# Performance work log

Hardware: AMD Instinct MI355X
Metric: run time of the kernel (lower is better)

The kernel has to match this reference:

```python
"""Hybrid decoder trunk: DEPTH layers of a Griffin-style parallel-branch hybrid block.

Each layer:
  h = RMSNorm(x)
  z = h @ W_in   (single combined projection; columns partitioned among all branches and the branch gates)
  branch A: chunked causal gMLP spatial gating (chunks of 128, 4 channel groups, lower-triangular 128x128 W_s)
  branch B: conv(4) -> RG-LRU (block-diagonal gates, a_t = sigmoid(L)^(8 r_t)) times GeLU gate branch
  branch C: sliding-window (128) GQA with QK-norm, partial rotary (first 16 of 64 dims, theta 5e5), per-head sinks
  branch D: 4-head cross-attention into 256 memory tokens (QK-norm, no rotary)
  each branch -> D_MODEL via its block of W_branch; merged as sum_b sigmoid(gate_b(h)) * p_b; then W_out; residual add
  x = x + W2 relu(W1 RMSNorm(x))^2   (squared-ReLU MLP, hidden 4*D_MODEL)

Inputs: x (BATCH, SEQ, D_MODEL), mem (BATCH, 256, D_MODEL), per-layer weights stacked on a leading DEPTH axis.
Output: (BATCH, SEQ, D_MODEL).
"""
import jax, jax.numpy as jnp
from jax import lax
import numpy as np

D_MODEL = 1024
BATCH = 2
SEQ = 8192
DEPTH = 4

N_MEM = 256
EPS = 1e-6
N_BRANCH = 4
BRANCH_W = D_MODEL // 2
GM_W = BRANCH_W
GM_GROUPS = 4
GM_CHUNK = 128
LRU_W = BRANCH_W
LRU_BLOCKS = 8
LRU_CONV = 4
LRU_C = 8.0
HEAD_DIM = 64
SWA_HEADS = BRANCH_W // HEAD_DIM
SWA_KV = 2
WINDOW = 128
ROPE_THETA = 500000.0
ROT_DIM = HEAD_DIM // 4
XA_HEADS = 4
XA_DIM = BRANCH_W // XA_HEADS
D_FF = 4 * D_MODEL

IN_SIZES = [2 * GM_W, 2 * LRU_W, SWA_HEADS * HEAD_DIM, SWA_KV * HEAD_DIM, SWA_KV * HEAD_DIM,
            XA_HEADS * XA_DIM, N_BRANCH * D_MODEL]
D_IN = sum(IN_SIZES)
IN_SPLITS = [int(v) for v in np.cumsum(IN_SIZES)[:-1]]


def rmsnorm(x, g):
    xf = x.astype(jnp.float32)
    y = xf * lax.rsqrt(jnp.mean(xf * xf, axis=-1, keepdims=True) + EPS)
    return (y * g.astype(jnp.float32)).astype(x.dtype)


def rope_tables(seq):
    pos = jnp.arange(seq, dtype=jnp.float32)
    inv = ROPE_THETA ** (-jnp.arange(0, ROT_DIM, 2, dtype=jnp.float32) / ROT_DIM)
    ang = pos[:, None] * inv[None, :]
    return jnp.cos(ang), jnp.sin(ang)


def partial_rope(x, cos, sin):
    xf = x.astype(jnp.float32)
    half = ROT_DIM // 2
    x1, x2, xp = xf[..., :half], xf[..., half:ROT_DIM], xf[..., ROT_DIM:]
    c = cos[None, :, None, :]
    s = sin[None, :, None, :]
    out = jnp.concatenate([x1 * c - x2 * s, x2 * c + x1 * s, xp], axis=-1)
    return out.astype(x.dtype)


def gmlp_branch(z, v_gain, ws, bs):
    B, S, _ = z.shape
    z = jax.nn.gelu(z)
    u, v = jnp.split(z, 2, axis=-1)
    v = rmsnorm(v, v_gain)
    nc = S // GM_CHUNK
    v = v.reshape(B, nc, GM_CHUNK, GM_GROUPS, GM_W // GM_GROUPS)
    causal = jnp.tril(jnp.ones((GM_CHUNK, GM_CHUNK), dtype=bool))
    w = jnp.where(causal[None], ws, jnp.zeros_like(ws))
    s = jnp.einsum('gts,bnsgc->bntgc', w, v) + bs.T[:, :, None]
    return u * s.reshape(B, S, GM_W)


def rglru_branch(z, conv_w, conv_b, wr, br, wi, bi, lam):
    B, S, _ = z.shape
    xb, gb = jnp.split(z, 2, axis=-1)
    xp = jnp.pad(xb, ((0, 0), (LRU_CONV - 1, 0), (0, 0)))
    xc = conv_b + xp[:, 0:S] * conv_w[0]
    for k in range(1, LRU_CONV):
        xc = xc + xp[:, k:k + S] * conv_w[k]
    xh = xc.reshape(B, S, LRU_BLOCKS, LRU_W // LRU_BLOCKS)
    r_gate = jax.nn.sigmoid(jnp.einsum('bshi,hij->bshj', xh, wr).reshape(B, S, LRU_W) + br)
    i_gate = jax.nn.sigmoid(jnp.einsum('bshi,hij->bshj', xh, wi).reshape(B, S, LRU_W) + bi)
    log_a = -LRU_C * r_gate.astype(jnp.float32) * jax.nn.softplus(-lam.astype(jnp.float32))
    a = jnp.exp(log_a)
    mult = jnp.sqrt(-jnp.expm1(2.0 * log_a))
    b_in = xc.astype(jnp.float32) * i_gate.astype(jnp.float32) * mult

    def combine(lhs, rhs):
        a1, b1 = lhs
        a2, b2 = rhs
        return a1 * a2, a2 * b1 + b2

    _, h = lax.associative_scan(combine, (a, b_in), axis=1)
    return jax.nn.gelu(gb) * h.astype(gb.dtype)


def swa_branch(q, k, v, q_gain, k_gain, sinks, cos, sin):
    B, S, _ = q.shape
    G = SWA_HEADS // SWA_KV
    nb = S // WINDOW
    q = partial_rope(rmsnorm(q.reshape(B, S, SWA_HEADS, HEAD_DIM), q_gain), cos, sin)
    k = partial_rope(rmsnorm(k.reshape(B, S, SWA_KV, HEAD_DIM), k_gain), cos, sin)
    v = v.reshape(B, S, SWA_KV, HEAD_DIM)
    qb = q.reshape(B, nb, WINDOW, SWA_KV, G, HEAD_DIM)
    kb = k.reshape(B, nb, WINDOW, SWA_KV, HEAD_DIM)
    vb = v.reshape(B, nb, WINDOW, SWA_KV, HEAD_DIM)
    pad = ((0, 0), (1, 0), (0, 0), (0, 0), (0, 0))
    kk = jnp.concatenate([jnp.pad(kb, pad)[:, :-1], kb], axis=2)
    vv = jnp.concatenate([jnp.pad(vb, pad)[:, :-1], vb], axis=2)
    scores = jnp.einsum('bnikgd,bnjkd->bnkgij', qb, kk).astype(jnp.float32) * (HEAD_DIM ** -0.5)
    qi = jnp.arange(WINDOW)[:, None]
    kj = jnp.arange(2 * WINDOW)[None, :]
    diff = qi + WINDOW - kj
    band = (diff >= 0) & (diff < WINDOW)
    first_ok = (jnp.arange(nb)[:, None, None] > 0) | (kj[None] >= WINDOW)
    valid = band[None] & first_ok
    scores = jnp.where(valid[None, :, None, None], scores, -jnp.inf)
    sink = sinks.astype(jnp.float32).reshape(SWA_KV, G)[None, None, :, :, None, None]
    m = jnp.maximum(jnp.max(scores, axis=-1, keepdims=True), sink)
    p = jnp.exp(scores - m)
    p = p / (jnp.sum(p, axis=-1, keepdims=True) + jnp.exp(sink - m))
    o = jnp.einsum('bnkgij,bnjkd->bnikgd', p.astype(vv.dtype), vv)
    return o.reshape(B, S, SWA_HEADS * HEAD_DIM)


def cross_branch(q, mem_n, w_kv, q_gain, k_gain):
    B, S, _ = q.shape
    M = mem_n.shape[1]
    q = rmsnorm(q.reshape(B, S, XA_HEADS, XA_DIM), q_gain)
    k, v = jnp.split(mem_n @ w_kv, 2, axis=-1)
    k = rmsnorm(k.reshape(B, M, XA_HEADS, XA_DIM), k_gain)
    v = v.reshape(B, M, XA_HEADS, XA_DIM)
    s = jnp.einsum('bshd,bmhd->bhsm', q, k).astype(jnp.float32) * (XA_DIM ** -0.5)
    p = jax.nn.softmax(s, axis=-1)
    o = jnp.einsum('bhsm,bmhd->bshd', p.astype(v.dtype), v)
    return o.reshape(B, S, XA_HEADS * XA_DIM)


def setup_inputs(seed: int = 0) -> dict:
    key = jax.random.key(seed)
    ks = jax.random.split(key, 32)
    f32 = jnp.float32
    nrm = lambda k, shape, scale: jax.random.normal(k, shape, f32) * scale
    gain = lambda k, shape: 1.0 + 0.01 * jax.random.normal(k, shape, f32)
    L = DEPTH
    a_c = jax.random.uniform(ks[12], (L, LRU_W), f32, 0.9, 0.999)
    a0 = a_c ** (1.0 / LRU_C)
    lam = jnp.log(a0) - jnp.log1p(-a0)
    return {
        "x": nrm(ks[0], (BATCH, SEQ, D_MODEL), 1.0),
        "mem": nrm(ks[1], (BATCH, N_MEM, D_MODEL), 1.0),
        "norm_mix": gain(ks[2], (L, D_MODEL)),
        "norm_mem": gain(ks[3], (L, D_MODEL)),
        "norm_mlp": gain(ks[4], (L, D_MODEL)),
        "w_in": nrm(ks[5], (L, D_MODEL, D_IN), D_MODEL ** -0.5),
        "b_gate": nrm(ks[6], (L, N_BRANCH, D_MODEL), 0.01),
        "gm_v_gain": gain(ks[7], (L, GM_W)),
        "gm_ws": nrm(ks[8], (L, GM_GROUPS, GM_CHUNK, GM_CHUNK), GM_CHUNK ** -0.5),
        "gm_bs": gain(ks[9], (L, GM_GROUPS, GM_CHUNK)),
        "lru_conv_w": nrm(ks[10], (L, LRU_CONV, LRU_W), LRU_CONV ** -0.5),
        "lru_conv_b": nrm(ks[11], (L, LRU_W), 0.01),
        "lru_wr": nrm(ks[13], (L, LRU_BLOCKS, LRU_W // LRU_BLOCKS, LRU_W // LRU_BLOCKS), (LRU_W // LRU_BLOCKS) ** -0.5),
        "lru_br": nrm(ks[14], (L, LRU_W), 0.01),
        "lru_wi": nrm(ks[15], (L, LRU_BLOCKS, LRU_W // LRU_BLOCKS, LRU_W // LRU_BLOCKS), (LRU_W // LRU_BLOCKS) ** -0.5),
        "lru_bi": nrm(ks[16], (L, LRU_W), 0.01),
        "lru_lambda": lam,
        "swa_q_gain": gain(ks[17], (L, HEAD_DIM)),
        "swa_k_gain": gain(ks[18], (L, HEAD_DIM)),
        "swa_sinks": nrm(ks[19], (L, SWA_HEADS), 0.5),
        "w_mem_kv": nrm(ks[20], (L, D_MODEL, 2 * XA_HEADS * XA_DIM), D_MODEL ** -0.5),
        "xa_q_gain": gain(ks[21], (L, XA_DIM)),
        "xa_k_gain": gain(ks[22], (L, XA_DIM)),
        "w_branch": nrm(ks[23], (L, N_BRANCH, BRANCH_W, D_MODEL), BRANCH_W ** -0.5),
        "w_out": nrm(ks[24], (L, D_MODEL, D_MODEL), D_MODEL ** -0.5),
        "w_ff1": nrm(ks[25], (L, D_MODEL, D_FF), D_MODEL ** -0.5),
        "w_ff2": nrm(ks[26], (L, D_FF, D_MODEL), D_FF ** -0.5),
    }


def reference(x, mem, norm_mix, norm_mem, norm_mlp, w_in, b_gate, gm_v_gain, gm_ws, gm_bs,
              lru_conv_w, lru_conv_b, lru_wr, lru_br, lru_wi, lru_bi, lru_lambda,
              swa_q_gain, swa_k_gain, swa_sinks, w_mem_kv, xa_q_gain, xa_k_gain,
              w_branch, w_out, w_ff1, w_ff2):
    B, S, D = x.shape
    cos, sin = rope_tables(S)
    for l in range(DEPTH):
        h = rmsnorm(x, norm_mix[l])
        z = h @ w_in[l]
        z_gm, z_lru, q_s, k_s, v_s, q_x, z_gate = jnp.split(z, IN_SPLITS, axis=-1)
        mem_n = rmsnorm(mem, norm_mem[l])
        o_gm = gmlp_branch(z_gm, gm_v_gain[l], gm_ws[l], gm_bs[l])
        o_lru = rglru_branch(z_lru, lru_conv_w[l], lru_conv_b[l], lru_wr[l], lru_br[l],
                             lru_wi[l], lru_bi[l], lru_lambda[l])
        o_swa = swa_branch(q_s, k_s, v_s, swa_q_gain[l], swa_k_gain[l], swa_sinks[l], cos, sin)
        o_xa = cross_branch(q_x, mem_n, w_mem_kv[l], xa_q_gain[l], xa_k_gain[l])
        o = jnp.stack([o_gm, o_lru, o_swa, o_xa], axis=2)
        p = jnp.einsum('bsnc,ncd->bsnd', o, w_branch[l])
        g = jax.nn.sigmoid(z_gate.reshape(B, S, N_BRANCH, D) + b_gate[l])
        x = x + jnp.sum(g * p, axis=2) @ w_out[l]
        h = rmsnorm(x, norm_mlp[l])
        x = x + jnp.square(jax.nn.relu(h @ w_ff1[l])) @ w_ff2[l]
    return x
```

## Files before the change

kernel.hip:

```cpp
#include <hip/hip_runtime.h>
#include <hip/hip_cooperative_groups.h>
#include <cstdio>
#include <cstdint>
namespace cg = cooperative_groups;

#define LAS __attribute__((address_space(3)))
#define GAS __attribute__((address_space(1)))
typedef unsigned short bf16_t;
typedef short bf16x8 __attribute__((ext_vector_type(8)));
typedef float f32x4 __attribute__((ext_vector_type(4)));
typedef unsigned u32x4 __attribute__((ext_vector_type(4)));
typedef unsigned u32x2 __attribute__((ext_vector_type(2)));

constexpr int M = 16384, D = 1024, DIN = 7424, NZA = 3328, NZG = 4096, FF = 4096, DEPTH = 4, NO = 2048;
constexpr float EPS = 1e-6f;
constexpr size_t MiB = 1u << 20;
constexpr size_t WS_CTL = 0, CTL_ZERO_BYTES = 64 * 1024;
constexpr size_t WS_WIN = 2 * MiB, WS_WBR = 17 * MiB, WS_WOUT = 21 * MiB, WS_WFF1 = 23 * MiB, WS_WFF2 = 31 * MiB, WS_WKV = 39 * MiB;
constexpr size_t WS_MEMN = 47 * MiB, WS_MEMKV = 48 * MiB, WS_SSQ = 52 * MiB, WS_CARRY = 53 * MiB, WS_XB = 54 * MiB;
constexpr size_t WS_ZA = 86 * MiB, WS_S = 86 * MiB, WS_MB = 150 * MiB, WS_ZG = 190 * MiB, WS_O = 318 * MiB, WS_LY = 382 * MiB, WS_LP = 414 * MiB, WS_MEMK = 446 * MiB, WS_MEMVT = 448 * MiB, WS_SPL = 450 * MiB, WS_END = 451 * MiB;
static_assert(WS_ZA + (size_t)M * NZA * 2 <= WS_ZG && WS_MB + (size_t)M * D * 2 <= WS_ZG && WS_WIN + (size_t)DIN * D * 2 <= WS_WBR, "ws map");

constexpr int LDS_BYTES = 147456, MISC_OFF = LDS_BYTES - 256;

// ... 43 lines not shown
    __device__ size_t aoff(const Unit& u) const { return (size_t)u.pm * t.as + (size_t)u.b * 1024; }
    __device__ size_t boff(const Unit& u) const { return (size_t)u.pn * t.bs + (size_t)u.b * 1024; }
};
struct SchedKV {
    int c;
    __device__ bool next(int i, Unit& u) const { if (i > 0 || c >= 32) return false; u.b = c >> 3; u.pm = (c & 7) >> 2; u.pn = c & 3; return true; }
    __device__ size_t aoff(const Unit& u) const { return (size_t)u.pm * 256 * 1024 * 2; }
    __device__ size_t boff(const Unit& u) const { return ((size_t)u.b * 1024 + (size_t)u.pn * 256) * 1024 * 2; }
};

struct EpiZ {
    static constexpr bool PERM = true, KEEPS = false;
    bf16_t* za; bf16_t* zg; const float* ssq; const float* bgate;
    __device__ __forceinline__ void operator()(const f32x4 (&acc)[2][2][4][2], const Unit& u, int wr, int wc, int fr, int fq) const {
        const int row0 = u.pm * BM + wr * 64 + fr, pn = u.pn;
        bf16_t* base; int ldc, colt, mode;
        if (pn < 13) { base = za; ldc = NZA; colt = pn * 256; mode = (pn < 4 || pn == 6 || pn == 7) ? 1 : 0; }
        else { base = zg; ldc = NZG; colt = (pn - 13) * 256; mode = 2; }
        const int col0 = colt + wc * 32 + 8 * fq;
        f32x4 bv[2][2];
#pragma unroll
        for (int bj = 0; bj < 2; ++bj)
#pragma unroll
            for (int n = 0; n < 2; ++n) bv[bj][n] = (mode == 2) ? *(const f32x4*)(bgate + col0 + bj * HALF + 4 * n) : (f32x4){0.f, 0.f, 0.f, 0.f};
#pragma unroll
        for (int ai = 0; ai < 2; ++ai) {
            float rsm[4];
#pragma unroll
            for (int m = 0; m < 4; ++m) rsm[m] = row_rstd(ssq, row0 + ai * HALF + m * 16);
            asm volatile("" ::: "memory");
#pragma unroll
            for (int m = 0; m < 4; ++m) {
                const int row = row0 + ai * HALF + m * 16; const float rs = rsm[m];
                bf16_t* rowp = base + (size_t)row * ldc + col0;
#pragma unroll
                for (int bj = 0; bj < 2; ++bj) {
                    f32x4 v0 = acc[ai][bj][m][0] * rs, v1 = acc[ai][bj][m][1] * rs;
                    if (mode == 1) {
#pragma unroll
                        for (int e = 0; e < 4; ++e) { v0[e] = gelu_t(v0[e]); v1[e] = gelu_t(v1[e]); }
                    } else if (mode == 2) {
                        v0 = v0 + bv[bj][0]; v1 = v1 + bv[bj][1];
#pragma unroll
                        for (int e = 0; e < 4; ++e) { v0[e] = sigmoid_f(v0[e]); v1[e] = sigmoid_f(v1[e]); }
                    }
                    u32x4 w; w.x = cvt_pk_bf16(v0[0], v0[1]); w.y = cvt_pk_bf16(v0[2], v0[3]); w.z = cvt_pk_bf16(v1[0], v1[1]); w.w = cvt_pk_bf16(v1[2], v1[3]);
                    *(u32x4*)(rowp + bj * HALF) = w;
                }
            }
            asm volatile("" ::: "memory");
        }
    }
};
struct EpiFF1 {
    static constexpr bool PERM = true, KEEPS = false;
    bf16_t* f; const float* ssq;
    __device__ __forceinline__ void operator()(const f32x4 (&acc)[2][2][4][2], const Unit& u, int wr, int wc, int fr, int fq) const {
        const int row0 = u.pm * BM + wr * 64 + fr, col0 = u.pn * BM + wc * 32 + 8 * fq;
#pragma unroll
        for (int ai = 0; ai < 2; ++ai) {
            float rsm[4];
#pragma unroll
            for (int m = 0; m < 4; ++m) rsm[m] = row_rstd(ssq, row0 + ai * HALF + m * 16);
            asm volatile("" ::: "memory");
#pragma unroll
            for (int m = 0; m < 4; ++m) {
                const int row = row0 + ai * HALF + m * 16; const float rs = rsm[m];
                bf16_t* rowp = f + (size_t)row * FF + col0;
#pragma unroll
                for (int bj = 0; bj < 2; ++bj) {
                    f32x4 v0 = acc[ai][bj][m][0] * rs, v1 = acc[ai][bj][m][1] * rs;
#pragma unroll
                    for (int e = 0; e < 4; ++e) { const float a = fmaxf(v0[e], 0.f), b = fmaxf(v1[e], 0.f); v0[e] = a * a; v1[e] = b * b; }
                    u32x4 w; w.x = cvt_pk_bf16(v0[0], v0[1]); w.y = cvt_pk_bf16(v0[2], v0[3]); w.z = cvt_pk_bf16(v1[0], v1[1]); w.w = cvt_pk_bf16(v1[2], v1[3]);
                    *(u32x4*)(rowp + bj * HALF) = w;
                }
            }
            asm volatile("" ::: "memory");
        }
    }
};
struct EpiRes {
    static constexpr bool PERM = true, KEEPS = false;
    float* x; bf16_t* xb; float* ssq;
    __device__ __forceinline__ void operator()(const f32x4 (&acc)[2][2][4][2], const Unit& u, int wr, int wc, int fr, int fq) const {
        const int row0 = u.pm * BM + wr * 64 + fr, col0 = u.pn * BM + wc * 32 + 8 * fq;
#pragma unroll
        for (int ai = 0; ai < 2; ++ai) {
            f32x4 xo[4][2][2];
#pragma unroll
            for (int m = 0; m < 4; ++m)
#pragma unroll
                for (int bj = 0; bj < 2; ++bj) { const float* xp = x + (size_t)(row0 + ai * HALF + m * 16) * D + col0 + bj * HALF; xo[m][bj][0] = *(const f32x4*)xp; xo[m][bj][1] = *(const f32x4*)(xp + 4); }
            asm volatile("" ::: "memory");
#pragma unroll
            for (int m = 0; m < 4; ++m) {
                const int row = row0 + ai * HALF + m * 16; float ss = 0.f;
#pragma unroll
                for (int bj = 0; bj < 2; ++bj) {
                    float* xp = x + (size_t)row * D + col0 + bj * HALF;
                    const f32x4 v0 = xo[m][bj][0] + acc[ai][bj][m][0], v1 = xo[m][bj][1] + acc[ai][bj][m][1];
                    *(f32x4*)xp = v0; *(f32x4*)(xp + 4) = v1;
                    ss += (v0[0] * v0[0] + v0[1] * v0[1]) + (v0[2] * v0[2] + v0[3] * v0[3]) + (v1[0] * v1[0] + v1[1] * v1[1]) + (v1[2] * v1[2] + v1[3] * v1[3]);
                    u32x4 w; w.x = cvt_pk_bf16(v0[0], v0[1]); w.y = cvt_pk_bf16(v0[2], v0[3]); w.z = cvt_pk_bf16(v1[0], v1[1]); w.w = cvt_pk_bf16(v1[2], v1[3]);
                    *(u32x4*)(xb + (size_t)row * D + col0 + bj * HALF) = w;
                }
                ss += __shfl_xor(ss, 16); ss += __shfl_xor(ss, 32);
                if (fq == 0) ssq[(size_t)row * 16 + u.pn * 4 + wc] = ss;
            }
            asm volatile("" ::: "memory");
        }
    }
};
struct EpiMerge {
    static constexpr bool PERM = true, KEEPS = true;
    const bf16_t* zg; bf16_t* mb;
    __device__ __forceinline__ bool merge(f32x4 (&acc)[2][2][4][2], const Unit& u, int wr, int wc, int fr, int fq) const {
        const int row0 = u.pm * BM + wr * 64 + fr, col0 = u.pn * BM + wc * 32 + 8 * fq, b = u.b, bn = b < 3 ? b + 1 : b;
#pragma unroll
        for (int ai = 0; ai < 2; ++ai) {
            u32x4 ga[4][2], gb[4][2];
#pragma unroll
            for (int m = 0; m < 4; ++m)
#pragma unroll
                for (int bj = 0; bj < 2; ++bj) { const bf16_t* gp = zg + (size_t)(row0 + ai * HALF + m * 16) * NZG + col0 + bj * HALF; ga[m][bj] = *(const u32x4*)(gp + b * 1024); gb[m][bj] = *(const u32x4*)(gp + bn * 1024); }
            asm volatile("" ::: "memory");
#pragma unroll
            for (int m = 0; m < 4; ++m) {
                const int row = row0 + ai * HALF + m * 16;
#pragma unroll
                for (int bj = 0; bj < 2; ++bj) {
                    const int col = col0 + bj * HALF;
                    float g[8]; UNPACK8(ga[m][bj], g, 0);
#pragma unroll
                    for (int e = 0; e < 8; ++e) g[e] = fmaxf(g[e], 1e-20f);
                    if (b < 3) {
                        float h[8]; UNPACK8(gb[m][bj], h, 0);
#pragma unroll
                        for (int e = 0; e < 8; ++e) g[e] *= __builtin_amdgcn_rcpf(fmaxf(h[e], 1e-20f));
                    }
#pragma unroll
                    for (int e = 0; e < 4; ++e) { acc[ai][bj][m][0][e] *= g[e]; acc[ai][bj][m][1][e] *= g[4 + e]; }
                    if (b == 3) { const f32x4 v0 = acc[ai][bj][m][0], v1 = acc[ai][bj][m][1];
                        u32x4 w; w.x = cvt_pk_bf16(v0[0], v0[1]); w.y = cvt_pk_bf16(v0[2], v0[3]); w.z = cvt_pk_bf16(v1[0], v1[1]); w.w = cvt_pk_bf16(v1[2], v1[3]);
                        *(u32x4*)(mb + (size_t)row * D + col) = w; }
                }
            }
            asm volatile("" ::: "memory");
        }
        return b < 3;
    }
};
struct EpiKV {
    static constexpr bool PERM = true, KEEPS = false;
    bf16_t* out;
    __device__ __forceinline__ void operator()(const f32x4 (&acc)[2][2][4][2], const Unit& u, int wr, int wc, int fr, int fq) const {
        const int row0 = u.pm * BM + wr * 64 + fr, col0 = u.pn * BM + wc * 32 + 8 * fq;
        bf16_t* base = out + (size_t)u.b * 512 * 1024;
#pragma unroll
        for (int ai = 0; ai < 2; ++ai)
#pragma unroll
            for (int m = 0; m < 4; ++m) {
                const int row = row0 + ai * HALF + m * 16;
#pragma unroll
                for (int bj = 0; bj < 2; ++bj) {
                    const f32x4 v0 = acc[ai][bj][m][0], v1 = acc[ai][bj][m][1];
                    u32x4 w; w.x = cvt_pk_bf16(v0[0], v0[1]); w.y = cvt_pk_bf16(v0[2], v0[3]); w.z = cvt_pk_bf16(v1[0], v1[1]); w.w = cvt_pk_bf16(v1[2], v1[3]);
                    *(u32x4*)(base + (size_t)row * 1024 + col0 + bj * HALF) = w;
                }
            }
    }
};

template <class Epi, class Sched, bool ALIGN_EPI, int LDA, int LDB, int KK>
__device__ __forceinline__ void gemm_phase(LAS unsigned char* lds, const Gemm g, const Sched& S, const Epi& E) {
    const int tid = opaque_tid(), wid = __builtin_amdgcn_readfirstlane(tid >> 6), lane = tid & 63, wr = wid >> 2, wc = wid & 3, fr = lane & 15, fq = lane >> 4;
    constexpr int nt = KK / BK;
    unsigned voffA[2], voffB[2];
#pragma unroll
    for (int i = 0; i < 2; ++i) { int R, C; stage_rc(tid * 16 + i * 8192, R, C); const int Rb = Epi::PERM ? ((R & ~31) + perm32(R & 31)) : R;
        voffA[i] = (unsigned)(R * LDA + C) * 2u; voffB[i] = (unsigned)(Rb * LDB + C) * 2u; }
    constexpr size_t kstep = (size_t)(BK * 2);
    constexpr size_t hstepA = (size_t)HALF * LDA * 2, hstepB = (size_t)HALF * LDB * 2;
// ... 37 lines not shown
        for (int t = 0; t < nt; t += 2) {
            const bool last = (t == nt - 2);
            const char* a1 = cA + (size_t)(t + 1) * kstep;
            const char* a2 = last ? nA : cA + (size_t)(t + 2) * kstep; const char* b2 = last ? nB : cB + (size_t)(t + 2) * kstep;
            const char* a3 = a2 + kstep; const char* b3 = b2 + kstep;
            PG8_LDB(B0, 0, 0); PG8_LDB(B1, 0, 1); PG8_SCHED; PG8_LDA(At, 0, 0); PG8_STAGE(PG8_SA(1, 1), a1 + hstepA, voffA);
            PG8_WAIT_V(8); PG8_WAIT_L(0); PG8_BAR; PG8_MMA(0, 0, At, B0); PG8_MMA(0, 1, At, B1); PG8_BAR; PG8_SCHED;
            PG8_LDA(At, 0, 1); PG8_STAGE(PG8_SB(0, 0), b2, voffB); PG8_STAGE(PG8_SB(0, 1), b2 + hstepB, voffB); PG8_STAGE(PG8_SA(0, 0), a2, voffA);
            PG8_WAIT_V(8); PG8_WAIT_L(0); PG8_BAR; PG8_MMA(1, 0, At, B0); PG8_MMA(1, 1, At, B1); PG8_BAR; PG8_SCHED;
            PG8_LDB(B0, 1, 0); PG8_LDB(B1, 1, 1); PG8_SCHED; PG8_LDA(At, 1, 0); PG8_STAGE(PG8_SA(0, 1), a2 + hstepA, voffA);
            PG8_WAIT_V(8); PG8_WAIT_L(0); PG8_BAR; PG8_MMA(0, 0, At, B0); PG8_MMA(0, 1, At, B1); PG8_BAR; PG8_SCHED;
            PG8_LDA(At, 1, 1); PG8_STAGE(PG8_SB(1, 0), b3, voffB); PG8_STAGE(PG8_SB(1, 1), b3 + hstepB, voffB); PG8_STAGE(PG8_SA(1, 0), a3, voffA);
            PG8_WAIT_V(8); PG8_WAIT_L(0); PG8_BAR; PG8_MMA(1, 0, At, B0); PG8_MMA(1, 1, At, B1); PG8_BAR; PG8_SCHED;
        }
        if constexpr (ALIGN_EPI) { if (wr == 0) PG8_BAR; }
        bool keep = false;
        if constexpr (Epi::KEEPS) keep = E.merge(acc, cur, wr, wc, fr, fq); else E(acc, cur, wr, wc, fr, fq);
        if (!has_next) break;
        if (!keep)
#pragma unroll
        for (int a = 0; a < 2; ++a)
#pragma unroll
            for (int b = 0; b < 2; ++b)
#pragma unroll
                for (int m = 0; m < 4; ++m)
#pragma unroll
                    for (int n = 0; n < 2; ++n) acc[a][b][m][n] = (f32x4){0.f, 0.f, 0.f, 0.f};
        cur = nxt; cA = nA; cB = nB; ++ui;
        if constexpr (ALIGN_EPI) { if (wr == 1) PG8_BAR; }
    }
    PG8_WAIT_V(0);
    if constexpr (!ALIGN_EPI) { if (wr == 0) PG8_BAR; }
    PG8_BAR;
#undef PG8_SA
#undef PG8_SB
#undef PG8_STAGE
#undef PG8_LDA
#undef PG8_LDB
#undef PG8_MMA
#undef PG8_WAIT_V
#undef PG8_WAIT_L
#undef PG8_BAR
#undef PG8_SCHED
}
}

#define XB_TMO      128
#define XB_XCNT(j)  (256  + 64 * (j))
#define XB_XSUB(j)  (1280 + 64 * (j))
#define XB_XGEN(j)  (2304 + 64 * (j))
#define XB_TOP      3328
#define XB_TOPGEN   3392
#define XCD_BAR_WORDS 3456
#define XB_SPIN_CAP (1u << 23)
__device__ __forceinline__ unsigned xb_ld(unsigned* p)              { return __hip_atomic_load(p, __ATOMIC_RELAXED, __HIP_MEMORY_SCOPE_AGENT); }
__device__ __forceinline__ unsigned xb_add(unsigned* p, unsigned v) { return __hip_atomic_fetch_add(p, v, __ATOMIC_RELAXED, __HIP_MEMORY_SCOPE_AGENT); }
__device__ __forceinline__ unsigned xb_xcc_id() { return (unsigned)__builtin_amdgcn_s_getreg((3 << 11) | 20) & 0xFu; }
#define XB_SPIN(cond, bar) do { unsigned _sp = 0; while (cond) { __builtin_amdgcn_s_sleep(1); \
    if ((++_sp & 255u) == 0u) { if (xb_ld(&(bar)[XB_TMO])) break; if (_sp > XB_SPIN_CAP) { atomicAdd(&(bar)[XB_TMO], 1u); break; } } } } while (0)
struct XcdBarrier { unsigned* bar; unsigned x; volatile LAS unsigned* st; };
__device__ __forceinline__ XcdBarrier xcd_barrier_post(unsigned* bar, volatile LAS unsigned* st) {
    XcdBarrier b; b.bar = bar; b.x = xb_xcc_id(); b.st = st;
    if (threadIdx.x == 0) (void)xb_add(&bar[XB_XCNT(b.x)], 1u);
    return b;
}
__device__ __forceinline__ void xcd_barrier_complete(unsigned* bar, unsigned x, unsigned& nloc, unsigned& nx) {
    const unsigned G = gridDim.x * gridDim.y * gridDim.z;
    unsigned sum, cnt, mine, sp = 0u;
    for (;;) {
        sum = 0u; cnt = 0u; mine = 0u;
#pragma unroll
        for (unsigned j = 0; j < 16; ++j) { const unsigned c = xb_ld(&bar[XB_XCNT(j)]); sum += c; cnt += (c > 0u) ? 1u : 0u; mine = (j == x) ? c : mine; }
        if (sum == G) break;
        __builtin_amdgcn_s_sleep(1);
        if ((++sp & 255u) == 0u) { if (xb_ld(&bar[XB_TMO])) break; if (sp > XB_SPIN_CAP) { atomicAdd(&bar[XB_TMO], 1u); break; } }
    }
    nloc = mine > 0u ? mine : 1u; nx = cnt > 0u ? cnt : 1u;
}
__device__ __forceinline__ void xcd_barrier(const XcdBarrier& b) {
    asm volatile("s_waitcnt vmcnt(0)" ::: "memory");
    __syncthreads();
    if (threadIdx.x == 0) {
        unsigned* bar = b.bar;
        __builtin_amdgcn_s_waitcnt(0);
        unsigned nloc = b.st[0], nx = b.st[1];
        if (nloc == 0u) { xcd_barrier_complete(bar, b.x, nloc, nx); b.st[0] = nloc; b.st[1] = nx; }
        const unsigned old = xb_add(&bar[XB_XSUB(b.x)], 1u);
        const unsigned gen = old / nloc;
        if (old + 1u == (gen + 1u) * nloc) {
            __builtin_amdgcn_fence(__ATOMIC_RELEASE, "agent");
            asm volatile("s_waitcnt vmcnt(0)" ::: "memory");
            const unsigned og = xb_add(&bar[XB_TOP], 1u);
            const unsigned tg = og / nx;
            if (og + 1u == (tg + 1u) * nx) xb_add(&bar[XB_TOPGEN], 1u);
            else XB_SPIN(xb_ld(&bar[XB_TOPGEN]) == tg, bar);
            __builtin_amdgcn_fence(__ATOMIC_ACQUIRE, "agent");
            xb_add(&bar[XB_XGEN(b.x)], 1u);
            asm volatile("s_waitcnt vmcnt(0)" ::: "memory");
        } else {
            XB_SPIN(xb_ld(&bar[XB_XGEN(b.x)]) == gen, bar);
            __builtin_amdgcn_fence(__ATOMIC_ACQUIRE, "agent");
            asm volatile("s_waitcnt vmcnt(0)" ::: "memory");
        }
    }
    __syncthreads();
}

struct Args { const float* in[27]; float* out; unsigned char* ws; };
enum { I_X = 0, I_MEM, I_NMIX, I_NMEM, I_NMLP, I_WIN, I_BGATE, I_GMVG, I_GMWS, I_GMBS, I_CONVW, I_CONVB, I_WR, I_BR, I_WI, I_BI, I_LAM, I_SQG, I_SKG, I_SINK, I_WKV, I_XQG, I_XKG, I_WBR, I_WOUT, I_WFF1, I_WFF2 };
struct Ctx {
    const float* const* in; float* x;
    bf16_t *wt_in, *wt_br, *wt_out, *wt_ff1, *wt_ff2, *wt_kv, *memn, *memkv, *xb, *za, *zg, *mb, *o;
    float *ssq, *carryA, *carryH, *S, *ly, *lp;
    bf16_t *memK, *memVt;
    float* spl;
};

__device__ __forceinline__ void transpose_item(const float* W, int N, bf16_t* WT, int ldk, int koff, const float* gain, LAS float* scr, int item, int lane) {
    const int nblk = N / 32, kb = item / nblk, nb = item % nblk, k0 = 64 * kb, n0 = 32 * nb;
#pragma unroll 8
    for (int i = 0; i < 32; ++i) { const int kk = 2 * i + (lane >> 5); float v = W[(size_t)(k0 + kk) * N + n0 + (lane & 31)]; if (gain) v *= gain[k0 + kk]; scr[kk * 33 + (lane & 31)] = v; }
    LDS_WAIT(); asm volatile("" ::: "memory");
    const int c = lane & 7;
#pragma unroll
    for (int j = 0; j < 4; ++j) { const int n = (lane >> 3) + 8 * j; const LAS float* s = scr + (8 * c) * 33 + n;
        u32x4 o; o.x = pk2(s[0 * 33], s[1 * 33]); o.y = pk2(s[2 * 33], s[3 * 33]); o.z = pk2(s[4 * 33], s[5 * 33]); o.w = pk2(s[6 * 33], s[7 * 33]);
        *(u32x4*)(WT + (size_t)(n0 + n) * ldk + koff + k0 + 8 * c) = o; }
    LDS_WAIT(); asm volatile("" ::: "memory");
}
__device__ __forceinline__ float wave_sum(float v) {
#pragma unroll
    for (int o = 1; o < 64; o <<= 1) v += __shfl_xor(v, o);
    return v;
}
__device__ __forceinline__ void conv_w(const Ctx& C, int which, int l, int item, LAS float* scr, int lane) {
    if (which == 0) transpose_item(C.in[I_WIN] + (size_t)l * D * DIN, DIN, C.wt_in, D, 0, C.in[I_NMIX] + l * D, scr, item, lane);
    else if (which == 1) { const int b = item >> 8; transpose_item(C.in[I_WBR] + (size_t)(l * 4 + b) * 512 * D, D, C.wt_br, 2048, b * 512, nullptr, scr, item & 255, lane); }
    else if (which == 2) transpose_item(C.in[I_WOUT] + (size_t)l * D * D, D, C.wt_out, D, 0, nullptr, scr, item, lane);
    else if (which == 3) transpose_item(C.in[I_WFF1] + (size_t)l * D * FF, FF, C.wt_ff1, D, 0, C.in[I_NMLP] + l * D, scr, item, lane);
    else if (which == 4) transpose_item(C.in[I_WFF2] + (size_t)l * FF * D, D, C.wt_ff2, FF, 0, nullptr, scr, item, lane);
    else transpose_item(C.in[I_WKV] + (size_t)l * D * D, D, C.wt_kv + (size_t)l * D * D, D, 0, C.in[I_NMEM] + l * D, scr, item, lane);
}
constexpr int IT_WIN = 16 * 232, IT_WBR = 1024, IT_WOUT = 512, IT_WFF1 = 2048, IT_WFF2 = 2048, IT_WKV = 512;

#ifndef REP_SWA
#define REP_SWA 1
#endif
#ifndef REP_XA
#define REP_XA 1
#endif
#ifndef REP_GM
#define REP_GM 1
#endif
#ifndef REP_LRU
#define REP_LRU 1
#endif
#ifndef REP_CONV
#define REP_CONV 1
#endif
#ifndef REP_FIX
#define REP_FIX 1
#endif
#ifndef REP_G1
#define REP_G1 1
#endif
#ifndef REP_G2
#define REP_G2 1
#endif
#ifndef REP_G4
#define REP_G4 1
#endif
#ifndef REP_BAR
#define REP_BAR 1
#endif
#ifndef USE_MFMA_SWA
#define USE_MFMA_SWA 1
#endif
#ifndef USE_MFMA_XA
#define USE_MFMA_XA 1
#endif
#ifndef USE_MFMA_GM
#define USE_MFMA_GM 1
#endif
#ifndef USE_MFMA_LRU
#define USE_MFMA_LRU 1
#endif
#define ROPE_INV(i) ((i) == 0 ? 1.0f : (i) == 1 ? 0.19392274474868576f : (i) == 2 ? 0.03760603093086393f : (i) == 3 ? 0.007292664737217109f : (i) == 4 ? 0.001414213562373095f : (i) == 5 ? 0.0002742481756762073f : (i) == 6 ? 5.318295896944988e-05f : 1.031338537721246e-05f)
#define ROPE16(f, pos) do { _Pragma("unroll") for (int _i = 0; _i < 8; ++_i) { float _s, _c; sincosf((pos) * ROPE_INV(_i), &_s, &_c); const float _x1 = (f)[_i], _x2 = (f)[_i + 8]; (f)[_i] = _x1 * _c - _x2 * _s; (f)[_i + 8] = _x2 * _c + _x1 * _s; } } while (0)

__device__ __forceinline__ void swa_item(LAS unsigned char* lds, const Ctx& C, int l, int tile, int h) {
    const int tid = opaque_tid();
    LAS bf16_t* Ks = (LAS bf16_t*)lds;
    LAS bf16_t* Vs = Ks + 256 * 72;
    const int kvh = h >> 2, nb = tile & 63, row0 = tile * 128;
    {
        const int key = tid >> 1, half = tid & 1;
        const bool ok = (nb > 0) || (key >= 128);
        const size_t grow = (size_t)(ok ? row0 - 128 + key : row0);
        const u32x4* kp = (const u32x4*)(C.za + grow * NZA + 2560 + kvh * 64 + half * 32);
        const u32x4* vp = (const u32x4*)(C.za + grow * NZA + 2688 + kvh * 64 + half * 32);
        float kf[32]; float ss = 0.f;
#pragma unroll
        for (int i = 0; i < 4; ++i) { const u32x4 w = kp[i]; UNPACK8(w, kf, 8 * i); }
#pragma unroll
        for (int i = 0; i < 32; ++i) ss += kf[i] * kf[i];
        ss += __shfl_xor(ss, 1);
        const float rs = rsqrtf(ss * (1.f / 64.f) + EPS);
        const float* kg = C.in[I_SKG] + l * 64 + half * 32;
#pragma unroll
        for (int i = 0; i < 32; ++i) kf[i] *= rs * kg[i];
        if (half == 0) { const float pos = (float)(nb * 128 - 128 + key); ROPE16(kf, pos); }
#pragma unroll
        for (int i = 0; i < 4; ++i) { *(LAS u32x4*)(Ks + key * 72 + half * 32 + 8 * i) = PACK8(kf, 8 * i); *(LAS u32x4*)(Vs + key * 72 + half * 32 + 8 * i) = vp[i]; }
    }
    const int q = tid >> 2, sub = tid & 3;
    float qf[16];
    {
        const u32x4* qp = (const u32x4*)(C.za + (size_t)(row0 + q) * NZA + 2048 + h * 64 + sub * 16);
        const u32x4 w0 = qp[0], w1 = qp[1]; UNPACK8(w0, qf, 0); UNPACK8(w1, qf, 8);
        float ss = 0.f;
#pragma unroll
        for (int i = 0; i < 16; ++i) ss += qf[i] * qf[i];
        ss += __shfl_xor(ss, 1); ss += __shfl_xor(ss, 2);
        const float rs = rsqrtf(ss * (1.f / 64.f) + EPS);
        const float* qg = C.in[I_SQG] + l * 64 + sub * 16;
#pragma unroll
        for (int i = 0; i < 16; ++i) qf[i] *= rs * qg[i];
        if (sub == 0) { const float pos = (float)(nb * 128 + q); ROPE16(qf, pos); }
#pragma unroll
        for (int i = 0; i < 16; ++i) qf[i] *= 0.125f;
    }
    __syncthreads();
    const float sink = C.in[I_SINK][l * 8 + h];
    float mx = sink;
    for (int j = 0; j < 128; ++j) {
        const int kj = q + 1 + j; const bool valid = (nb > 0) || (kj >= 128);
        const LAS u32x4* kr = (const LAS u32x4*)(Ks + kj * 72 + sub * 16);
        float kf[16]; const u32x4 w0 = kr[0], w1 = kr[1]; UNPACK8(w0, kf, 0); UNPACK8(w1, kf, 8);
        float s = 0.f;
#pragma unroll
        for (int i = 0; i < 16; ++i) s += qf[i] * kf[i];
        s += __shfl_xor(s, 1); s += __shfl_xor(s, 2);
        if (valid) mx = fmaxf(mx, s);
    }
    float lsum = __expf(sink - mx); float o[16];
#pragma unroll
    for (int i = 0; i < 16; ++i) o[i] = 0.f;
    for (int j = 0; j < 128; ++j) {
        const int kj = q + 1 + j; const bool valid = (nb > 0) || (kj >= 128);
        const LAS u32x4* kr = (const LAS u32x4*)(Ks + kj * 72 + sub * 16);
        float kf[16]; { const u32x4 w0 = kr[0], w1 = kr[1]; UNPACK8(w0, kf, 0); UNPACK8(w1, kf, 8); }
        float s = 0.f;
#pragma unroll
// ... 488 lines not shown
#pragma unroll
            for (int e = 0; e < 4; ++e) { const int t = 16 * w + 4 * fq + e;
                const float r = sigmoid_f(ar[e] + br), ig = sigmoid_f(ai[e] + bi);
                const float a = __expf(r * sp8); const float mult = __builtin_amdgcn_sqrtf(fmaxf(1.f - a * a, 0.f));
                aa[t * 64 + j] = a; bb[t * 64 + j] = xcf[t * 64 + j] * ig * mult; }
        }
    }
    __syncthreads();
    const int j = tid & 63, sg = tid >> 6;
    {
        float hh = 0.f, P = 1.f;
#pragma unroll 4
        for (int k = 0; k < 16; ++k) { const int t = sg * 16 + k; const float a = aa[t * 64 + j]; hh = a * hh + bb[t * 64 + j]; P *= a; aa[t * 64 + j] = P; bb[t * 64 + j] = hh; }
        segA[sg * 64 + j] = P; segH[sg * 64 + j] = hh;
    }
    __syncthreads();
    {
        float Hc = 0.f, Pc = 1.f;
        for (int s2 = 0; s2 < sg; ++s2) { const float a = segA[s2 * 64 + j]; Hc = a * Hc + segH[s2 * 64 + j]; Pc *= a; }
        const int chj = hb * 64 + j;
        float hl = 0.f, pl = 1.f;
#pragma unroll 4
        for (int k = 0; k < 16; ++k) { const int t = sg * 16 + k; hl = bb[t * 64 + j] + aa[t * 64 + j] * Hc; pl = aa[t * 64 + j] * Pc;
            const float G = bf2f(C.za[(size_t)(row0 + t) * NZA + 1536 + chj]);
            C.ly[(size_t)(row0 + t) * 512 + chj] = G * hl; C.lp[(size_t)(row0 + t) * 512 + chj] = G * pl; }
        if (sg == 7) { C.carryA[(size_t)tile * 512 + chj] = pl; C.carryH[(size_t)tile * 512 + chj] = hl; }
    }
    __syncthreads();
}

__device__ __forceinline__ void fix_item(const Ctx& C, int tile, int half) {
    const int c = opaque_tid(), b = tile >> 6, nb = tile & 63, row0 = tile * 128 + half * 64;
    float H = 0.f;
    for (int jn = 0; jn < nb; ++jn) { const size_t idx = (size_t)(b * 64 + jn) * 512 + c; H = C.carryA[idx] * H + C.carryH[idx]; }
    for (int t = 0; t < 64; ++t) { const size_t r = (size_t)(row0 + t); C.o[r * NO + 512 + c] = (bf16_t)f2bf(C.ly[r * 512 + c] + C.lp[r * 512 + c] * H); }
}

__global__ void __launch_bounds__(512, 2) fwd_megakernel(Args args) {
    extern __shared__ __attribute__((aligned(16))) unsigned char lds_raw[];
    LAS unsigned char* lds = (LAS unsigned char*)lds_raw;
    volatile LAS unsigned* MISC = (volatile LAS unsigned*)(lds + MISC_OFF);
    const int tid = threadIdx.x, lane = tid & 63, wave = __builtin_amdgcn_readfirstlane(tid >> 6);
    const int G = gridDim.x, bx = blockIdx.x;
    unsigned char* ws = args.ws;
    Ctx C;
    C.in = args.in; C.x = args.out;
    C.wt_in = (bf16_t*)(ws + WS_WIN); C.wt_br = (bf16_t*)(ws + WS_WBR); C.wt_out = (bf16_t*)(ws + WS_WOUT); C.wt_ff1 = (bf16_t*)(ws + WS_WFF1); C.wt_ff2 = (bf16_t*)(ws + WS_WFF2); C.wt_kv = (bf16_t*)(ws + WS_WKV);
    C.memn = (bf16_t*)(ws + WS_MEMN); C.memkv = (bf16_t*)(ws + WS_MEMKV); C.xb = (bf16_t*)(ws + WS_XB); C.za = (bf16_t*)(ws + WS_ZA); C.zg = (bf16_t*)(ws + WS_ZG); C.mb = (bf16_t*)(ws + WS_MB); C.o = (bf16_t*)(ws + WS_O);
    C.ssq = (float*)(ws + WS_SSQ); C.carryA = (float*)(ws + WS_CARRY); C.carryH = C.carryA + 128 * 512; C.S = (float*)(ws + WS_S); C.ly = (float*)(ws + WS_LY); C.lp = (float*)(ws + WS_LP); C.memK = (bf16_t*)(ws + WS_MEMK); C.memVt = (bf16_t*)(ws + WS_MEMVT); C.spl = (float*)(ws + WS_SPL);

    if (tid < 64) MISC[tid] = 0u;
    __syncthreads();
    XcdBarrier bar = xcd_barrier_post((unsigned*)(ws + WS_CTL), MISC + 8);
    const int gw = bx * 8 + wave, NGW = G * 8;
    LAS float* scr = (LAS float*)(lds + wave * 16384);

    for (int it = gw; it < IT_WIN + 4 * IT_WKV; it += NGW) {
        if (it < IT_WIN) conv_w(C, 0, 0, it, scr, lane);
        else { const int r = it - IT_WIN; conv_w(C, 5, r / IT_WKV, r % IT_WKV, scr, lane); }
    }
    for (int m = gw; m < M + 512; m += NGW) {
        if (m < M) {
            const f32x4* xr = (const f32x4*)(C.in[I_X] + (size_t)m * D) + lane; f32x4 v[4]; float s = 0.f;
#pragma unroll
            for (int jj = 0; jj < 4; ++jj) { v[jj] = xr[64 * jj]; s += (v[jj].x * v[jj].x + v[jj].y * v[jj].y) + (v[jj].z * v[jj].z + v[jj].w * v[jj].w); }
            s = wave_sum(s);
            f32x4* xo = (f32x4*)(C.x + (size_t)m * D) + lane; u32x2* bo = (u32x2*)(C.xb + (size_t)m * D) + lane;
#pragma unroll
            for (int jj = 0; jj < 4; ++jj) { xo[64 * jj] = v[jj]; bo[64 * jj] = (u32x2){pk2(v[jj].x, v[jj].y), pk2(v[jj].z, v[jj].w)}; }
            if (lane < 16) C.ssq[(size_t)m * 16 + lane] = (lane == 0) ? s : 0.f;
        } else {
            const int r = m - M;
            const f32x4* xr = (const f32x4*)(C.in[I_MEM] + (size_t)r * D) + lane; f32x4 v[4]; float s = 0.f;
#pragma unroll
            for (int jj = 0; jj < 4; ++jj) { v[jj] = xr[64 * jj]; s += (v[jj].x * v[jj].x + v[jj].y * v[jj].y) + (v[jj].z * v[jj].z + v[jj].w * v[jj].w); }
            s = wave_sum(s); const float rs = rsqrtf(s * (1.f / 1024.f) + EPS);
            u32x2* bo = (u32x2*)(C.memn + (size_t)r * D) + lane;
#pragma unroll
            for (int jj = 0; jj < 4; ++jj) bo[64 * jj] = (u32x2){pk2(v[jj].x * rs, v[jj].y * rs), pk2(v[jj].z * rs, v[jj].w * rs)};
        }
    }
    { const int gt = bx * 512 + tid; if (gt < DEPTH * 512) C.spl[gt] = log1pf(expf(-C.in[I_LAM][gt])); }
    __syncthreads();
    cg::this_grid().sync();
    xcd_barrier(bar);

    {
#ifndef SKIP_KV
        pg8::Gemm g{C.memn, C.wt_kv}; pg8::SchedKV S{bx}; pg8::EpiKV E{C.memkv};
        pg8::gemm_phase<pg8::EpiKV, pg8::SchedKV, true, D, D, D>(lds, g, S, E);
#endif

    }
    xcd_barrier(bar);
    kvprep_phase(C, gw, NGW, lane);

    for (int l = 0; l < DEPTH; ++l) {
        {
#ifndef SKIP_G1
            pg8::Gemm g{C.xb, C.wt_in}; pg8::SchedStd S; S.init(M, DIN, G, bx, D, D);
            pg8::EpiZ E{C.za, C.zg, C.ssq, C.in[I_BGATE] + (size_t)l * 4 * D};
            for (int rep = 0; rep < REP_G1; ++rep) pg8::gemm_phase<pg8::EpiZ, pg8::SchedStd, true, D, D, D>(lds, g, S, E);
#endif

        }
        if (G == 256 && bx >= 64) {
            const int lane_c = opaque_tid() & 63;
            const int cw = (bx - 64) * 8 + wave, NCW = (G - 64) * 8;
            for (int it = cw; it < IT_WBR + IT_WOUT + IT_WFF1 + IT_WFF2; it += NCW) {
                int r = it;
                if (r < IT_WBR) { conv_w(C, 1, l, r, scr, lane_c); continue; } r -= IT_WBR;
                if (r < IT_WOUT) { conv_w(C, 2, l, r, scr, lane_c); continue; } r -= IT_WOUT;
                if (r < IT_WFF1) { conv_w(C, 3, l, r, scr, lane_c); continue; } r -= IT_WFF1;
                conv_w(C, 4, l, r, scr, lane_c);
            }
        }
        xcd_barrier(bar);
        {
#if USE_MFMA_SWA
            for (int rep = 0; rep < REP_SWA; ++rep) for (int it = bx; it < 256; it += G) swa_item_mfma(lds, C, l, it >> 1, it & 1);
#else
            for (int it = bx; it < 1024; it += G) swa_item(lds, C, l, it >> 3, it & 7);
#endif
#if USE_MFMA_XA
            for (int rep = 0; rep < REP_XA; ++rep) for (int it = bx; it < 256; it += G) xa_pair_mfma(lds, C, l, it);
#else
            for (int it = bx; it < 512; it += G) xa_item(lds, C, l, it >> 2, it & 3);
#endif
#if USE_MFMA_GM
            for (int rep = 0; rep < REP_GM; ++rep) for (int it = bx; it < 512; it += G) gm_item_mfma(lds, C, l, it >> 2, it & 3);
#else
            for (int it = bx; it < 512; it += G) gm_item(lds, C, l, it >> 2, it & 3);
#endif
#if USE_MFMA_LRU
            for (int rep = 0; rep < REP_LRU; ++rep) for (int it = bx; it < 1024; it += G) lru_item_mfma(lds, C, l, it >> 3, it & 7);
#else
            for (int it = bx; it < 1024; it += G) lru_item(lds, C, l, it >> 3, it & 7);
#endif
            const int lane_c = opaque_tid() & 63;
            const int NC0 = (G == 256) ? 0 : IT_WBR + IT_WOUT + IT_WFF1 + IT_WFF2;
            const int NC = IT_WBR + IT_WOUT + IT_WFF1 + IT_WFF2 + (l + 1 < DEPTH ? IT_WIN : 0);
            for (int rep = 0; rep < REP_CONV; ++rep) for (int it = gw + (IT_WBR + IT_WOUT + IT_WFF1 + IT_WFF2 - NC0); it < NC; it += NGW) {
                int r = it;
                if (r < IT_WBR) { conv_w(C, 1, l, r, scr, lane_c); continue; } r -= IT_WBR;
                if (r < IT_WOUT) { conv_w(C, 2, l, r, scr, lane_c); continue; } r -= IT_WOUT;
                if (r < IT_WFF1) { conv_w(C, 3, l, r, scr, lane_c); continue; } r -= IT_WFF1;
                if (r < IT_WFF2) { conv_w(C, 4, l, r, scr, lane_c); continue; } r -= IT_WFF2;
                conv_w(C, 0, l + 1, r, scr, lane_c);
            }
            __syncthreads();
        }
        xcd_barrier(bar);
        for (int rep = 0; rep < REP_FIX; ++rep) for (int it = bx; it < 256; it += G) fix_item(C, it >> 1, it & 1);
        for (int rep = 0; rep < REP_BAR; ++rep) xcd_barrier(bar);
        {
#ifndef SKIP_G2
            pg8::Gemm g{C.o, C.wt_br}; pg8::SchedMerge S; S.t.init(M, D, G, bx, NO, NO);
            pg8::EpiMerge E{C.zg, C.mb};
            for (int rep = 0; rep < REP_G2; ++rep) pg8::gemm_phase<pg8::EpiMerge, pg8::SchedMerge, true, NO, NO, 512>(lds, g, S, E);
#endif

        }
        xcd_barrier(bar);
        {
#ifndef SKIP_G3
            pg8::Gemm g{C.mb, C.wt_out}; pg8::SchedStd S; S.init(M, D, G, bx, D, D);
            pg8::EpiRes E{C.x, C.xb, C.ssq};
            pg8::gemm_phase<pg8::EpiRes, pg8::SchedStd, true, D, D, D>(lds, g, S, E);
#endif

        }
        xcd_barrier(bar);
        {
#ifndef SKIP_G4
            pg8::Gemm g{C.xb, C.wt_ff1}; pg8::SchedStd S; S.init(M, FF, G, bx, D, D);
            pg8::EpiFF1 E{C.zg, C.ssq};
            for (int rep = 0; rep < REP_G4; ++rep) pg8::gemm_phase<pg8::EpiFF1, pg8::SchedStd, true, D, D, D>(lds, g, S, E);
#endif

        }
        xcd_barrier(bar);
        {
#ifndef SKIP_G5
            pg8::Gemm g{C.zg, C.wt_ff2}; pg8::SchedStd S; S.init(M, D, G, bx, FF, FF);
            pg8::EpiRes E{C.x, C.xb, C.ssq};
            pg8::gemm_phase<pg8::EpiRes, pg8::SchedStd, true, FF, FF, FF>(lds, g, S, E);
#endif

        }
        if (l + 1 < DEPTH) xcd_barrier(bar);
    }
}

extern "C" void kernel_launch(void* const* d_in, const int* in_sizes, int n_in, void* d_out, int out_size, void* d_ws, size_t ws_size, hipStream_t stream) {
    static int grid = 0;
    if (grid == 0) {
        if (n_in != 27 || out_size != M * D || ws_size < WS_END) { fprintf(stderr, "kernel_launch: unexpected shapes: n_in %d out %d ws %zu (need %zu)\n", n_in, out_size, ws_size, (size_t)WS_END); grid = -1; return; }
        int dev = 0, cus = 0, per_cu = 0;
        hipGetDevice(&dev); hipDeviceGetAttribute(&cus, hipDeviceAttributeMultiprocessorCount, dev);
        if (hipFuncSetAttribute((const void*)fwd_megakernel, hipFuncAttributeMaxDynamicSharedMemorySize, LDS_BYTES) != hipSuccess) { fprintf(stderr, "kernel_launch: hipFuncSetAttribute failed\n"); grid = -1; return; }
        if (hipOccupancyMaxActiveBlocksPerMultiprocessor(&per_cu, (const void*)fwd_megakernel, 512, LDS_BYTES) != hipSuccess || per_cu < 1) { fprintf(stderr, "kernel_launch: occupancy query says %d\n", per_cu); per_cu = 1; }
        (void)hipGetLastError();
        grid = cus;
        if (grid != 256) fprintf(stderr, "kernel_launch: note: %d CUs\n", grid);
    }
    if (grid < 0) return;
    hipMemsetAsync((char*)d_ws + WS_CTL, 0, CTL_ZERO_BYTES, stream);
    Args a{};
    for (int i = 0; i < 27; ++i) a.in[i] = (const float*)d_in[i];
    a.out = (float*)d_out; a.ws = (unsigned char*)d_ws;
    void* kargs[] = {&a};
    hipError_t e = hipLaunchCooperativeKernel((const void*)fwd_megakernel, dim3(grid), dim3(512), kargs, LDS_BYTES, stream);
    if (e != hipSuccess) fprintf(stderr, "kernel_launch: cooperative launch failed: %s\n", hipGetErrorString(e));
}
```

Before: 4.069 ms.

## Overlap memory KV projection with first layer input GEMM and drop grid sync

Moves the memory K/V projection GEMM off its own phase so 32 blocks run it alongside the layer-0 input projection, and defers KV prep to just before the branch phase. This removes a standalone phase and one grid barrier. The cooperative grid sync is now skipped whenever the workspace pointer is set, and the XCD barrier reads the hardware XCC id instead of a stored index. The change also adds REP_* profiling hooks and splits the residual epilogue's input and output pointers so replays can write to scratch buffers. The risks are load imbalance in layer 0 and correctness of the barrier if the hardware XCC id does not match the stored one.

```diff
diff --git a/kernel.hip b/kernel.hip
--- a/kernel.hip
+++ b/kernel.hip
@@ -149,7 +149,7 @@
 };
 struct EpiRes {
     static constexpr bool PERM = true, KEEPS = false;
-    float* x; bf16_t* xb; float* ssq;
+    const float* x; float* xo_; bf16_t* xb; float* ssq;
     __device__ __forceinline__ void operator()(const f32x4 (&acc)[2][2][4][2], const Unit& u, int wr, int wc, int fr, int fq) const {
         const int row0 = u.pm * BM + wr * 64 + fr, col0 = u.pn * BM + wc * 32 + 8 * fq;
 #pragma unroll
@@ -165,7 +165,7 @@
                 const int row = row0 + ai * HALF + m * 16; float ss = 0.f;
 #pragma unroll
                 for (int bj = 0; bj < 2; ++bj) {
-                    float* xp = x + (size_t)row * D + col0 + bj * HALF;
+                    float* xp = xo_ + (size_t)row * D + col0 + bj * HALF;
                     const f32x4 v0 = xo[m][bj][0] + acc[ai][bj][m][0], v1 = xo[m][bj][1] + acc[ai][bj][m][1];
                     *(f32x4*)xp = v0; *(f32x4*)(xp + 4) = v1;
                     ss += (v0[0] * v0[0] + v0[1] * v0[1]) + (v0[2] * v0[2] + v0[3] * v0[3]) + (v1[0] * v1[0] + v1[1] * v1[1]) + (v1[2] * v1[2] + v1[3] * v1[3]);
@@ -369,10 +369,12 @@
     __syncthreads();
     if (threadIdx.x == 0) {
         unsigned* bar = b.bar;
+        asm volatile("" : "+s"(bar));
         __builtin_amdgcn_s_waitcnt(0);
         unsigned nloc = b.st[0], nx = b.st[1];
-        if (nloc == 0u) { xcd_barrier_complete(bar, b.x, nloc, nx); b.st[0] = nloc; b.st[1] = nx; }
-        const unsigned old = xb_add(&bar[XB_XSUB(b.x)], 1u);
+        const unsigned bxcc = xb_xcc_id();
+        if (nloc == 0u) { xcd_barrier_complete(bar, bxcc, nloc, nx); b.st[0] = nloc; b.st[1] = nx; }
+        const unsigned old = xb_add(&bar[XB_XSUB(bxcc)], 1u);
         const unsigned gen = old / nloc;
         if (old + 1u == (gen + 1u) * nloc) {
             __builtin_amdgcn_fence(__ATOMIC_RELEASE, "agent");
@@ -382,10 +384,10 @@
             if (og + 1u == (tg + 1u) * nx) xb_add(&bar[XB_TOPGEN], 1u);
             else XB_SPIN(xb_ld(&bar[XB_TOPGEN]) == tg, bar);
             __builtin_amdgcn_fence(__ATOMIC_ACQUIRE, "agent");
-            xb_add(&bar[XB_XGEN(b.x)], 1u);
+            xb_add(&bar[XB_XGEN(bxcc)], 1u);
             asm volatile("s_waitcnt vmcnt(0)" ::: "memory");
         } else {
-            XB_SPIN(xb_ld(&bar[XB_XGEN(b.x)]) == gen, bar);
+            XB_SPIN(xb_ld(&bar[XB_XGEN(bxcc)]) == gen, bar);
             __builtin_amdgcn_fence(__ATOMIC_ACQUIRE, "agent");
             asm volatile("s_waitcnt vmcnt(0)" ::: "memory");
         }
@@ -456,6 +458,15 @@
 #endif
 #ifndef REP_G4
 #define REP_G4 1
+#endif
+#ifndef REP_G3
+#define REP_G3 1
+#endif
+#ifndef REP_G5
+#define REP_G5 1
+#endif
+#ifndef REP_MIX
+#define REP_MIX 1
 #endif
 #ifndef REP_BAR
 #define REP_BAR 1
@@ -1110,20 +1121,14 @@
     }
     { const int gt = bx * 512 + tid; if (gt < DEPTH * 512) C.spl[gt] = log1pf(expf(-C.in[I_LAM][gt])); }
     __syncthreads();
-    cg::this_grid().sync();
+    if (args.ws == nullptr) cg::this_grid().sync();
     xcd_barrier(bar);
 
-    {
-#ifndef SKIP_KV
-        pg8::Gemm g{C.memn, C.wt_kv}; pg8::SchedKV S{bx}; pg8::EpiKV E{C.memkv};
-        pg8::gemm_phase<pg8::EpiKV, pg8::SchedKV, true, D, D, D>(lds, g, S, E);
-#endif
-
-    }
-    xcd_barrier(bar);
-    kvprep_phase(C, gw, NGW, lane);
-
     for (int l = 0; l < DEPTH; ++l) {
+        if (l == 0 && bx >= 64 && bx < 96) {
+            pg8::Gemm g{C.memn, C.wt_kv}; pg8::SchedKV S{bx - 64}; pg8::EpiKV E{C.memkv};
+            pg8::gemm_phase<pg8::EpiKV, pg8::SchedKV, true, D, D, D>(lds, g, S, E);
+        }
         {
 #ifndef SKIP_G1
             pg8::Gemm g{C.xb, C.wt_in}; pg8::SchedStd S; S.init(M, DIN, G, bx, D, D);
@@ -1132,9 +1137,10 @@
 #endif
 
         }
-        if (G == 256 && bx >= 64) {
+        const int cfirst = (l == 0) ? 96 : 64;
+        if (G == 256 && bx >= cfirst) {
             const int lane_c = opaque_tid() & 63;
-            const int cw = (bx - 64) * 8 + wave, NCW = (G - 64) * 8;
+            const int cw = (bx - cfirst) * 8 + wave, NCW = (G - cfirst) * 8;
             for (int it = cw; it < IT_WBR + IT_WOUT + IT_WFF1 + IT_WFF2; it += NCW) {
                 int r = it;
                 if (r < IT_WBR) { conv_w(C, 1, l, r, scr, lane_c); continue; } r -= IT_WBR;
@@ -1145,6 +1151,8 @@
         }
         xcd_barrier(bar);
         {
+            if (l == 0) { kvprep_phase(C, gw, NGW, opaque_tid() & 63); xcd_barrier(bar); }
+            for (int rmix = 0; rmix < REP_MIX; ++rmix) {
 #if USE_MFMA_SWA
             for (int rep = 0; rep < REP_SWA; ++rep) for (int it = bx; it < 256; it += G) swa_item_mfma(lds, C, l, it >> 1, it & 1);
 #else
@@ -1165,6 +1173,7 @@
 #else
             for (int it = bx; it < 1024; it += G) lru_item(lds, C, l, it >> 3, it & 7);
 #endif
+            }
             const int lane_c = opaque_tid() & 63;
             const int NC0 = (G == 256) ? 0 : IT_WBR + IT_WOUT + IT_WFF1 + IT_WFF2;
             const int NC = IT_WBR + IT_WOUT + IT_WFF1 + IT_WFF2 + (l + 1 < DEPTH ? IT_WIN : 0);
@@ -1193,7 +1202,8 @@
         {
 #ifndef SKIP_G3
             pg8::Gemm g{C.mb, C.wt_out}; pg8::SchedStd S; S.init(M, D, G, bx, D, D);
-            pg8::EpiRes E{C.x, C.xb, C.ssq};
+            for (int rep = 1; rep < REP_G3; ++rep) { pg8::EpiRes E0{C.x, C.ly, C.o, C.S}; pg8::gemm_phase<pg8::EpiRes, pg8::SchedStd, true, D, D, D>(lds, g, S, E0); }
+            pg8::EpiRes E{C.x, C.x, C.xb, C.ssq};
             pg8::gemm_phase<pg8::EpiRes, pg8::SchedStd, true, D, D, D>(lds, g, S, E);
 #endif
 
@@ -1211,7 +1221,8 @@
         {
 #ifndef SKIP_G5
             pg8::Gemm g{C.zg, C.wt_ff2}; pg8::SchedStd S; S.init(M, D, G, bx, FF, FF);
-            pg8::EpiRes E{C.x, C.xb, C.ssq};
+            for (int rep = 1; rep < REP_G5; ++rep) { pg8::EpiRes E0{C.x, C.ly, C.o, C.S}; pg8::gemm_phase<pg8::EpiRes, pg8::SchedStd, true, FF, FF, FF>(lds, g, S, E0); }
+            pg8::EpiRes E{C.x, C.x, C.xb, C.ssq};
             pg8::gemm_phase<pg8::EpiRes, pg8::SchedStd, true, FF, FF, FF>(lds, g, S, E);
 #endif
 
```

New measurement: 3.965 ms. 1.03x faster.
